# Performance work log

Measured on AMD Instinct MI355X. Metric: run time of the kernel, lower is better.

## Reference

```python
"""Two-layer hybrid decoder trunk with parallel head groups (Hymba-style) and adaLN conditioning.

Each layer is one mixer sub-layer with sandwich RMSNorm and adaLN shift/scale/gate from c:
  h   = RMSNorm_pre(x) * (1 + scale(c)) + shift(c)
  u   = h @ W_in                    (one combined projection, columns split among all head groups)
  y   = concat[FoX(8 heads), RWKV-7(4 heads), MultiPool(4 groups)] * SiLU(gate cols)
  x   = x + gate(c) * RMSNorm_post(y @ W_out)
All mixers are causal (position t reads positions <= t).

Inputs:  x (BATCH, SEQ, D_MODEL) float32, c (BATCH, D_MODEL) float32, per-layer weights stacked on a
         leading DEPTH axis.
Output:  (BATCH, SEQ, D_MODEL)
"""
import jax, jax.numpy as jnp
from jax import lax
import numpy as np

D_MODEL = 1024
BATCH = 8
SEQ = 4096
DEPTH = 2

HEAD_DIM = 64
FOX_HEADS = 8
FOX_W = FOX_HEADS * HEAD_DIM
RWKV_HEADS = 4
RWKV_W = RWKV_HEADS * HEAD_DIM
POOL_GROUPS = 4
POOL_GROUP_DIM = 64
POOL_W = POOL_GROUPS * POOL_GROUP_DIM
POOL_WINDOWS = (2, 4, 8, 16)
D_MIX = FOX_W + RWKV_W + POOL_W
RWKV_DECAY_RANK = 64
RWKV_ICL_RANK = 64
RWKV_SHIFT_W = 3 * RWKV_W + RWKV_DECAY_RANK + RWKV_ICL_RANK
Q_BLOCK = 128
NORM_EPS = 1e-6
RWKV_GN_EPS = 64e-5
DECAY_SCALE = float(np.exp(-0.5))
IN_SPLITS = (FOX_W, FOX_W, FOX_W, FOX_HEADS, RWKV_SHIFT_W, POOL_W, D_MIX)
D_IN = int(sum(IN_SPLITS))
IN_IDX = [int(i) for i in np.cumsum(IN_SPLITS)[:-1]]
RWKV_IDX = [int(i) for i in np.cumsum((RWKV_W, RWKV_W, RWKV_W, RWKV_DECAY_RANK))]


def rms_norm(z, g):
    zf = z.astype(jnp.float32)
    y = zf * lax.rsqrt(jnp.mean(zf * zf, axis=-1, keepdims=True) + NORM_EPS)
    return (y * g.astype(jnp.float32)).astype(z.dtype)


def token_shift(z):
    return jnp.pad(z, ((0, 0), (1, 0), (0, 0)))[:, :-1]


def fox_attention(q, k, v, f_logit, q_gain, k_gain, f_bias):
    """Forgetting attention: softmax(q k^T / sqrt(d) + cum[t] - cum[s]) over s <= t, 128-query blocks."""
    B, S, _ = q.shape

    def heads(z):
        return z.reshape(B, S, FOX_HEADS, HEAD_DIM).transpose(0, 2, 1, 3)

    qh = rms_norm(heads(q), q_gain).astype(jnp.float32) * (HEAD_DIM ** -0.5)
    kh = rms_norm(heads(k), k_gain).astype(jnp.float32)
    vh = heads(v).astype(jnp.float32)
    log_f = jax.nn.log_sigmoid((f_logit + f_bias).astype(jnp.float32))
    cum = jnp.cumsum(log_f, axis=1).transpose(0, 2, 1)
    outs = []
    for i in range(S // Q_BLOCK):
        q0 = i * Q_BLOCK
        L = q0 + Q_BLOCK
        s = jnp.einsum('bhqd,bhkd->bhqk', qh[:, :, q0:L], kh[:, :, :L])
        s = s + cum[:, :, q0:L, None] - cum[:, :, None, :L]
        causal = jnp.arange(L)[None, :] <= (q0 + jnp.arange(Q_BLOCK))[:, None]
        p = jax.nn.softmax(jnp.where(causal, s, -jnp.inf), axis=-1)
        outs.append(jnp.einsum('bhqk,bhkd->bhqd', p, vh[:, :, :L]))
    o = jnp.concatenate(outs, axis=2)
    return o.transpose(0, 2, 1, 3).reshape(B, S, FOX_W).astype(q.dtype)


def rwkv7_time_mix(z, mu, w0, w2, a0, a2, k_k, k_a, r_k, ln_g, ln_b):
    """RWKV-7 time mixing on the projected columns z (B,S,RWKV_SHIFT_W).
    State S (per head, N_v x N_k): S_t = S_{t-1} (diag(w_t) - kk^T (a*kk)) + v_t^T k_t ; o_t = S_t r_t."""
    B, S, _ = z.shape
    zf = z.astype(jnp.float32)
    zf = zf + (token_shift(zf) - zf) * mu.astype(jnp.float32)
    r, k, v, wd, ad = jnp.split(zf, RWKV_IDX, axis=-1)
    log_w = -DECAY_SCALE * jax.nn.sigmoid(w0 + jnp.tanh(wd) @ w2)
    a = jax.nn.sigmoid(a0 + ad @ a2)
    kk = (k * k_k).reshape(B, S, RWKV_HEADS, HEAD_DIM)
    kk = kk / jnp.maximum(jnp.linalg.norm(kk, axis=-1, keepdims=True), 1e-12)
    k = k * (1.0 + (a - 1.0) * k_a)

    def hd(t):
        return t.reshape(B, S, RWKV_HEADS, HEAD_DIM)

    rh, kh, vh, ah = hd(r), hd(k), hd(v), hd(a)
    wh = jnp.exp(hd(log_w))
    xs = tuple(t.transpose(1, 0, 2, 3) for t in (rh, wh, kh, vh, kk, ah))

    def step(state, inp):
        r_t, w_t, k_t, v_t, kk_t, a_t = inp
        sa = jnp.einsum('bhij,bhj->bhi', state, -kk_t)
        state = (state * w_t[:, :, None, :]
                 + sa[..., :, None] * (kk_t * a_t)[:, :, None, :]
                 + v_t[..., :, None] * k_t[:, :, None, :])
        return state, jnp.einsum('bhij,bhj->bhi', state, r_t)

    state0 = jnp.zeros((B, RWKV_HEADS, HEAD_DIM, HEAD_DIM), jnp.float32)
    _, o = lax.scan(step, state0, xs)
    o = o.transpose(1, 0, 2, 3)
    mean = jnp.mean(o, axis=-1, keepdims=True)
    var = jnp.mean(jnp.square(o - mean), axis=-1, keepdims=True)
    o = ((o - mean) * lax.rsqrt(var + RWKV_GN_EPS)).reshape(B, S, RWKV_W) * ln_g + ln_b
    bonus = jnp.sum(rh * kh * r_k, axis=-1, keepdims=True) * vh
    return (o + bonus.reshape(B, S, RWKV_W)).astype(z.dtype)


def trailing_mean(z, w):
    """Mean of z over positions max(0, t-w+1)..t via cumulative sums; z (B,S,C)."""
    S = z.shape[1]
    cs = jnp.pad(jnp.cumsum(z, axis=1), ((0, 0), (1, 0), (0, 0)))
    upper = cs[:, 1:]
    lower = jnp.pad(cs, ((0, 0), (w - 1, 0), (0, 0)))[:, :S]
    count = jnp.minimum(jnp.arange(S) + 1, w).astype(jnp.float32)
    return (upper - lower) / count[None, :, None]


def multiscale_pool(p, pool_w, pool_scale):
    """PoolFormer-style causal pooling: group g uses window POOL_WINDOWS[g]; (mean - token), per-group linear, per-channel scale."""
    B, S, _ = p.shape
    pf = p.astype(jnp.float32).reshape(B, S, POOL_GROUPS, POOL_GROUP_DIM)
    pooled = jnp.stack([trailing_mean(pf[:, :, g], w) - pf[:, :, g]
                        for g, w in enumerate(POOL_WINDOWS)], axis=2)
    y = jnp.einsum('bsgc,gcd->bsgd', pooled, pool_w.astype(jnp.float32))
    return (y.reshape(B, S, POOL_W) * pool_scale).astype(p.dtype)


def setup_inputs(seed: int = 0) -> dict:
    key = jax.random.key(seed)
    ks = jax.random.split(key, 24)
    nrm = lambda k, shape: jax.random.normal(k, shape, jnp.float32)
    L, D = DEPTH, D_MODEL
    return {
        "x": nrm(ks[0], (BATCH, SEQ, D)),
        "c": nrm(ks[1], (BATCH, D)),
        "ada_w": nrm(ks[2], (L, D, 3 * D)) * D ** -0.5,
        "ada_b": nrm(ks[3], (L, 3 * D)) * 0.02,
        "norm_pre": 1.0 + 0.05 * nrm(ks[4], (L, D)),
        "norm_post": 1.0 + 0.05 * nrm(ks[5], (L, D)),
        "w_in": nrm(ks[6], (L, D, D_IN)) * D ** -0.5,
        "fox_q_gain": 1.0 + 0.05 * nrm(ks[7], (L, HEAD_DIM)),
        "fox_k_gain": 1.0 + 0.05 * nrm(ks[8], (L, HEAD_DIM)),
        "fox_f_bias": 2.0 + 0.5 * nrm(ks[9], (L, FOX_HEADS)),
        "rwkv_mu": jax.random.uniform(ks[10], (L, RWKV_SHIFT_W), jnp.float32),
        "rwkv_w0": 0.5 * nrm(ks[11], (L, RWKV_W)),
        "rwkv_w2": nrm(ks[12], (L, RWKV_DECAY_RANK, RWKV_W)) * 0.1,
        "rwkv_a0": 0.1 * nrm(ks[13], (L, RWKV_W)),
        "rwkv_a2": nrm(ks[14], (L, RWKV_ICL_RANK, RWKV_W)) * 0.1,
        "rwkv_k_k": 0.85 + 0.05 * nrm(ks[15], (L, RWKV_W)),
        "rwkv_k_a": 1.0 + 0.05 * nrm(ks[16], (L, RWKV_W)),
        "rwkv_r_k": 0.1 * nrm(ks[17], (L, RWKV_HEADS, HEAD_DIM)),
        "rwkv_ln_g": 1.0 + 0.05 * nrm(ks[18], (L, RWKV_W)),
        "rwkv_ln_b": 0.02 * nrm(ks[19], (L, RWKV_W)),
        "pool_w": nrm(ks[20], (L, POOL_GROUPS, POOL_GROUP_DIM, POOL_GROUP_DIM)) * POOL_GROUP_DIM ** -0.5,
        "pool_scale": 1.0 + 0.1 * nrm(ks[21], (L, POOL_W)),
        "w_out": nrm(ks[22], (L, D_MIX, D)) * D_MIX ** -0.5,
    }


def reference(x, c, ada_w, ada_b, norm_pre, norm_post, w_in, fox_q_gain, fox_k_gain, fox_f_bias,
              rwkv_mu, rwkv_w0, rwkv_w2, rwkv_a0, rwkv_a2, rwkv_k_k, rwkv_k_a, rwkv_r_k,
              rwkv_ln_g, rwkv_ln_b, pool_w, pool_scale, w_out):
    for l in range(DEPTH):
        mod = jax.nn.silu(c) @ ada_w[l] + ada_b[l]
        shift, scale, gate = jnp.split(mod[:, None, :], 3, axis=-1)
        h = rms_norm(x, norm_pre[l]) * (1.0 + scale) + shift
        u = h @ w_in[l]
        q, k, v, f_logit, z_rwkv, p_pool, g = jnp.split(u, IN_IDX, axis=-1)
        y_fox = fox_attention(q, k, v, f_logit, fox_q_gain[l], fox_k_gain[l], fox_f_bias[l])
        y_rwkv = rwkv7_time_mix(z_rwkv, rwkv_mu[l], rwkv_w0[l], rwkv_w2[l], rwkv_a0[l], rwkv_a2[l],
                                rwkv_k_k[l], rwkv_k_a[l], rwkv_r_k[l], rwkv_ln_g[l], rwkv_ln_b[l])
        y_pool = multiscale_pool(p_pool, pool_w[l], pool_scale[l])
        y = jnp.concatenate([y_fox, y_rwkv, y_pool], axis=-1) * jax.nn.silu(g)
        x = x + gate * rms_norm(y @ w_out[l], norm_post[l])
    return x
```

## Files before the change

kernel.hip:

```cpp
#include <hip/hip_runtime.h>
#include <hip/hip_bf16.h>
#include <cstdio>
#include <cstdint>

constexpr int NB = 8, SEQ = 4096, DM = 1024, MTOK = NB * SEQ, NL = 2;
constexpr int D_IN = 3720, NU = 3840;
constexpr int UQ = 0, UK = 512, UV = 1024, UR = 1536  , UP = 2432  , UG = 2688  , UF = 3712  ;
constexpr int SQ = 0, SF = 1536, SR = 1544, SP = 2440, SG = 2696;
constexpr float C2 = 0.125f * 1.4426950408889634f;
constexpr float LOG2E = 1.4426950408889634f;
constexpr float DECAY_SCALE = 0.6065306597126334f;

typedef unsigned short bf16_t;
typedef short bf16x8 __attribute__((ext_vector_type(8)));
typedef float f32x4 __attribute__((ext_vector_type(4)));
typedef unsigned u32x4 __attribute__((ext_vector_type(4)));
typedef unsigned u32x2 __attribute__((ext_vector_type(2)));

__device__ __forceinline__ unsigned f2bf(float f) { unsigned u = __builtin_bit_cast(unsigned, f); return (u + 0x7fffu + ((u >> 16) & 1u)) >> 16; }
__device__ __forceinline__ unsigned pk2(float lo, float hi) { return f2bf(lo) | (f2bf(hi) << 16); }
__device__ __forceinline__ float bf2f(unsigned short b) { return __builtin_bit_cast(float, (unsigned)b << 16); }
__device__ __forceinline__ float bflo(unsigned w) { return __builtin_bit_cast(float, w << 16); }
__device__ __forceinline__ float bfhi(unsigned w) { return __builtin_bit_cast(float, w & 0xffff0000u); }
__device__ __forceinline__ float sigmoidf_(float x) { return 1.f / (1.f + __expf(-x)); }
// ... 570 lines not shown
  __device__ __forceinline__ bool next(int,AttnUnit&u)const{
    if(threadIdx.x==0){ *slot=__hip_atomic_fetch_add(ctr,1u,__ATOMIC_RELAXED,__HIP_MEMORY_SCOPE_AGENT); }
    __syncthreads(); const unsigned t=*slot; __syncthreads();
    if(t>=(unsigned)(BATCH*NHEAD*NQB))return false; u.qb=NQB-1-(int)(t/(BATCH*NHEAD)); u.bh=(int)(t%(BATCH*NHEAD)); return true; }
  __device__ __forceinline__ void a_ready(const AttnUnit&)const{}
  __device__ __forceinline__ void done(const AttnUnit&)const{}
};
template<class Sched,int THRL=8> __device__ __forceinline__ void attn_phase(char*lds,const AttnTensors&T,const Sched&S){
  AttnUnit u;
  for(int i=0;S.next(i,u);++i){ S.a_ready(u); attn_unit<THRL>(u.bh/NHEAD,u.bh%NHEAD,u.qb,T.Q,T.K,T.V,T.G,T.CB,T.TS,T.O,lds); S.done(u); }
}
#undef SBAR
#undef WAIT_BAR
}

__device__ __forceinline__ int src_col(int n) {
    if (n < 1024) { const int cp = n & 255; return (n & ~255) + 64 * ((cp >> 5) & 3) + 32 * (cp >> 7) + (cp & 31); }
    if (n < 1536) return n;
    if (n < UP) return n - UR + SR;
    if (n < UG) return -1;
    if (n < UF) return n - UG + SG;
    if (n < UF + 8) return n - UF + SF;
    return -2;
}
__device__ __forceinline__ void phase_weights(const Params& p, unsigned char* lds) {
    float (*tile)[65] = (float (*)[65])lds;
    const int tid = otid();
    constexpr int T_IN = (NU / 64) * (DM / 64), T_OUT = (DM / 64) * (DM / 64), PER_L = T_IN + T_OUT;
    for (int it = blockIdx.x; it < NL * PER_L; it += gridDim.x) {
        const int l = it / PER_L; int r = it % PER_L;
        if (r < T_IN) {
            const int nt = r / (DM / 64), kt = r % (DM / 64), n0 = nt * 64, k0 = kt * 64;
            const float* W = p.w_in + (size_t)l * DM * D_IN;
            for (int e = tid; e < 64 * 64; e += NTHREADS) {
                const int kk = e >> 6, nn = e & 63, n = n0 + nn, sc = src_col(n);
                float v = 0.f;
                if (sc >= 0) v = W[(size_t)(k0 + kk) * D_IN + sc];
                else if (sc == -1) {
                    const int g = (n - UP) >> 6, d = (n - UP) & 63;
                    const float* pw = p.pool_w + ((size_t)l * 4 + g) * 64 * 64;
                    const float* wr = W + (size_t)(k0 + kk) * D_IN + SP + g * 64;
                    float s = 0.f;
                    for (int cc = 0; cc < 64; ++cc) s += wr[cc] * pw[cc * 64 + d];
                    v = s;
                }
                tile[kk][nn] = v;
            }
            __syncthreads();
            bf16_t* WT = (bf16_t*)(p.ws + WS_WT) + (size_t)l * NU * DM;
            for (int e = tid; e < 64 * 32; e += NTHREADS) {
                const int nn = e >> 5, kp = (e & 31) * 2;
                *(unsigned*)(WT + (size_t)(n0 + nn) * DM + k0 + kp) = pk2(tile[kp][nn], tile[kp + 1][nn]);
            }
            __syncthreads();
        } else {
            r -= T_IN;
            const int nt = r / (DM / 64), kt = r % (DM / 64), n0 = nt * 64, k0 = kt * 64;
            const float* W = p.w_out + (size_t)l * DM * DM;
            for (int e = tid; e < 64 * 64; e += NTHREADS) { const int kk = e >> 6, nn = e & 63; tile[kk][nn] = W[(size_t)(k0 + kk) * DM + n0 + nn]; }
            __syncthreads();
            bf16_t* WOT = (bf16_t*)(p.ws + WS_WOT) + (size_t)l * DM * DM;
            for (int e = tid; e < 64 * 32; e += NTHREADS) {
                const int nn = e >> 5, kp = (e & 31) * 2;
                *(unsigned*)(WOT + (size_t)(n0 + nn) * DM + k0 + kp) = pk2(tile[kp][nn], tile[kp + 1][nn]);
            }
            __syncthreads();
        }
    }
}

__device__ __forceinline__ void phase_mod(const Params& p, unsigned char* lds) {
    float (*sc)[DM] = (float (*)[DM])lds;
    float (*red)[NB][64] = (float (*)[NB][64])(lds + 32768);
    const int tid = otid();
    if ((int)blockIdx.x >= NL * 48) return;
    for (int e = tid; e < NB * DM; e += NTHREADS) sc[e / DM][e % DM] = siluf_(p.c[e]);
    __syncthreads();
    float* mod = (float*)(p.ws + WS_MOD);
    const int kg = tid >> 6, cl = tid & 63;
    for (int it = blockIdx.x; it < NL * 48; it += gridDim.x) {
        const int l = it / 48, n = (it % 48) * 64 + cl;
        const float* W = p.ada_w + (size_t)l * DM * 3072 + n;
        float acc[NB];
#pragma unroll
        for (int b = 0; b < NB; ++b) acc[b] = 0.f;
#pragma unroll 8
        for (int k = kg * 128; k < kg * 128 + 128; ++k) {
            const float w = W[(size_t)k * 3072];
#pragma unroll
            for (int b = 0; b < NB; ++b) acc[b] += sc[b][k] * w;
        }
#pragma unroll
        for (int b = 0; b < NB; ++b) red[kg][b][cl] = acc[b];
        __syncthreads();
        {
            const int b = tid >> 6;
            float s = p.ada_b[l * 3072 + n];
#pragma unroll
            for (int g = 0; g < 8; ++g) s += red[g][b][cl];
            mod[((size_t)l * NB + b) * 3072 + n] = s;
        }
        __syncthreads();
    }
}

__device__ __forceinline__ void row_h_store(const f32x4 (&v)[4], float rinv, const float* npre, const float* mod_lb, bf16_t* xnrow, int lane) {
#pragma unroll
    for (int j = 0; j < 4; ++j) {
        const int c = j * 256 + lane * 4;
        const f32x4 g = *(const f32x4*)(npre + c), sh = *(const f32x4*)(mod_lb + c), scl = *(const f32x4*)(mod_lb + 1024 + c);
        f32x4 h;
#pragma unroll
        for (int i = 0; i < 4; ++i) h[i] = v[j][i] * rinv * g[i] * (1.f + scl[i]) + sh[i];
        u32x2 w; w.x = pk2(h[0], h[1]); w.y = pk2(h[2], h[3]);
        *(u32x2*)(xnrow + c) = w;
    }
}
__device__ __forceinline__ void phase_rows(const Params& p, int mode, int l) {
    const int tid = otid(), lane = tid & 63, wv = tid >> 6;
    const int gw = blockIdx.x * 8 + wv, ngw = gridDim.x * 8;
    const float* mod = (const float*)(p.ws + WS_MOD);
    bf16_t* XN = (bf16_t*)(p.ws + WS_XN);
    const bf16_t* Z = (const bf16_t*)(p.ws + WS_Z);
    for (int m = gw; m < MTOK; m += ngw) {
        const int b = m / SEQ;
        f32x4 v[4];
        if (mode == 0) {
#pragma unroll
            for (int j = 0; j < 4; ++j) v[j] = *(const f32x4*)(p.x + (size_t)m * DM + j * 256 + lane * 4);
            float s = 0.f;
#pragma unroll
            for (int j = 0; j < 4; ++j) s += v[j][0] * v[j][0] + v[j][1] * v[j][1] + v[j][2] * v[j][2] + v[j][3] * v[j][3];
            const float rinv = rsqrtf(wave_sum(s) * (1.f / DM) + 1e-6f);
            row_h_store(v, rinv, p.norm_pre, mod + ((size_t)0 * NB + b) * 3072, XN + (size_t)m * DM, lane);
        } else {
            f32x4 z[4];
#pragma unroll
            for (int j = 0; j < 4; ++j) { const u32x2 zw = *(const u32x2*)(Z + (size_t)m * DM + j * 256 + lane * 4); z[j] = (f32x4){bflo(zw.x), bfhi(zw.x), bflo(zw.y), bfhi(zw.y)}; }
            float s = 0.f;
#pragma unroll
            for (int j = 0; j < 4; ++j) s += z[j][0] * z[j][0] + z[j][1] * z[j][1] + z[j][2] * z[j][2] + z[j][3] * z[j][3];
            const float rz = rsqrtf(wave_sum(s) * (1.f / DM) + 1e-6f);
            const float* xold = (l == 0) ? p.x : p.out;
            const float* mod_lb = mod + ((size_t)l * NB + b) * 3072;
            float s2 = 0.f;
#pragma unroll
            for (int j = 0; j < 4; ++j) {
                const int c = j * 256 + lane * 4;
                const f32x4 xo = *(const f32x4*)(xold + (size_t)m * DM + c), gp = *(const f32x4*)(p.norm_post + l * DM + c), gt = *(const f32x4*)(mod_lb + 2048 + c);
#pragma unroll
                for (int i = 0; i < 4; ++i) { v[j][i] = xo[i] + gt[i] * (z[j][i] * rz * gp[i]); s2 += v[j][i] * v[j][i]; }
                *(f32x4*)(p.out + (size_t)m * DM + c) = v[j];
            }
            if (l + 1 < NL) {
                const float rinv = rsqrtf(wave_sum(s2) * (1.f / DM) + 1e-6f);
                row_h_store(v, rinv, p.norm_pre + (l + 1) * DM, mod + ((size_t)(l + 1) * NB + b) * 3072, XN + (size_t)m * DM, lane);
            }
        }
    }
}

template <int MODE>
__device__ __forceinline__ void phase_gemm_simple(unsigned char* lds, const bf16_t* A, const bf16_t* Bt, void* Cout, int M, int N, int K, const float* qg, const float* kg) {
    bf16_t (*As)[40] = (bf16_t (*)[40])lds;
    bf16_t (*Bs)[40] = (bf16_t (*)[40])(lds + 128 * 40 * 2);
    const int tid = otid(), lane = tid & 63, wv = tid >> 6;
    const int ntn = N / 64, ntm = M / 128;
    for (int it = blockIdx.x; it < ntm * ntn; it += gridDim.x) {
        const int tm = it / ntn, tn = it % ntn, m0 = tm * 128, n0 = tn * 64;
        f32x4 acc[4];
#pragma unroll
        for (int n = 0; n < 4; ++n) acc[n] = (f32x4){0.f, 0.f, 0.f, 0.f};
        for (int k0 = 0; k0 < K; k0 += 32) {
            {
                const int r = tid >> 2, ch = tid & 3;
                *(u32x4*)(&As[r][ch * 8]) = *(const u32x4*)(A + (size_t)(m0 + r) * K + k0 + ch * 8);
                if (tid < 256) *(u32x4*)(&Bs[r][ch * 8]) = *(const u32x4*)(Bt + (size_t)(n0 + r) * K + k0 + ch * 8);
            }
            __syncthreads();
            const bf16x8 a = *(const bf16x8*)(&As[wv * 16 + (lane & 15)][(lane >> 4) * 8]);
#pragma unroll
            for (int n = 0; n < 4; ++n) {
                const bf16x8 b = *(const bf16x8*)(&Bs[n * 16 + (lane & 15)][(lane >> 4) * 8]);
                acc[n] = __builtin_amdgcn_mfma_f32_16x16x32_bf16(a, b, acc[n], 0, 0, 0);
            }
            __syncthreads();
        }
        if (MODE == 0) {
            bf16_t* C = (bf16_t*)Cout;
            float scale[4] = {1.f, 1.f, 1.f, 1.f};
            float gain[4] = {1.f, 1.f, 1.f, 1.f};
            if (n0 < 1024) {
#pragma unroll
                for (int r = 0; r < 4; ++r) {
                    float s = acc[0][r] * acc[0][r] + acc[1][r] * acc[1][r] + acc[2][r] * acc[2][r] + acc[3][r] * acc[3][r];
                    s += __shfl_xor(s, 1); s += __shfl_xor(s, 2); s += __shfl_xor(s, 4); s += __shfl_xor(s, 8);
                    scale[r] = rsqrtf(s * (1.f / 64.f) + 1e-6f) * (n0 < 512 ? C2 : 1.f);
                }
#pragma unroll
                for (int n = 0; n < 4; ++n) gain[n] = (n0 < 512 ? qg : kg)[n * 16 + (lane & 15)];
            }
#pragma unroll
            for (int n = 0; n < 4; ++n)
#pragma unroll
                for (int r = 0; r < 4; ++r)
                    C[(size_t)(m0 + wv * 16 + (lane >> 4) * 4 + r) * N + n0 + n * 16 + (lane & 15)] = (bf16_t)f2bf(acc[n][r] * scale[r] * gain[n]);
        } else {
            float* C = (float*)Cout;
#pragma unroll
            for (int n = 0; n < 4; ++n)
#pragma unroll
                for (int r = 0; r < 4; ++r) C[(size_t)(m0 + wv * 16 + (lane >> 4) * 4 + r) * N + n0 + n * 16 + (lane & 15)] = acc[n][r];
        }
    }
}

__device__ __forceinline__ void phase_cum(const Params& p, int l, unsigned char* lds) {
    float (*wtot)[8] = (float (*)[8])lds;
    const int tid = otid(), lane = tid & 63, wv = tid >> 6;
    const bf16_t* U = (const bf16_t*)(p.ws + WS_U);
    float* CB = (float*)(p.ws + WS_CB);
    for (int b = blockIdx.x; b < NB; b += gridDim.x) {
        float pre[8][8];
        float run[8];
#pragma unroll
        for (int h = 0; h < 8; ++h) run[h] = 0.f;
#pragma unroll
        for (int i = 0; i < 8; ++i) {
            const u32x4 w = *(const u32x4*)(U + (size_t)(b * SEQ + tid * 8 + i) * NU + UF);
            float f[8] = {bflo(w.x), bfhi(w.x), bflo(w.y), bfhi(w.y), bflo(w.z), bfhi(w.z), bflo(w.w), bfhi(w.w)};
#pragma unroll
            for (int h = 0; h < 8; ++h) {
                const float xx = f[h] + p.f_bias[l * 8 + h];
                const float ls = fminf(xx, 0.f) - __logf(1.f + __expf(-fabsf(xx)));
                run[h] += -ls * LOG2E;
                pre[i][h] = run[h];
            }
        }
        float exc[8];
#pragma unroll
        for (int h = 0; h < 8; ++h) {
            float v = run[h];
#pragma unroll
            for (int o = 1; o < 64; o <<= 1) { const float t = __shfl_up(v, o); if (lane >= o) v += t; }
            if (lane == 63) wtot[wv][h] = v;
            exc[h] = v - run[h];
        }
        __syncthreads();
#pragma unroll
        for (int h = 0; h < 8; ++h) { float base = 0.f; for (int w2 = 0; w2 < wv; ++w2) base += wtot[w2][h]; exc[h] += base; }
#pragma unroll
        for (int h = 0; h < 8; ++h)
#pragma unroll
            for (int i = 0; i < 8; ++i) CB[((size_t)b * 8 + h) * SEQ + tid * 8 + i] = exc[h] + pre[i][h];
        float* cbe = (float*)(lds + 256);
        float* cbq0 = cbe + 512;
#pragma unroll
        for (int h = 0; h < 8; ++h) { if ((tid & 7) == 7) cbe[h * 64 + (tid >> 3)] = exc[h] + pre[7][h]; if ((tid & 31) == 0) cbq0[h * 16 + (tid >> 5)] = exc[h] + pre[0][h]; }
        __syncthreads();
        {
            float gq = fabsf(p.q_gain[l * 64 + lane]), gk = fabsf(p.k_gain[l * 64 + lane]);
#pragma unroll
            for (int o = 1; o < 64; o <<= 1) { gq = fmaxf(gq, __shfl_xor(gq, o)); gk = fmaxf(gk, __shfl_xor(gk, o)); }
            const float dskip = 2.f * 1.02f * (64.f * C2) * gq * gk + 52.f;
            int* TS = (int*)(p.ws + WS_TS);
            for (int it = wv; it < 8 * 16; it += 8) {
                const int h = it >> 4, qb = it & 15, nt = 4 * qb + 4;
                const bool pr = (lane < nt) && (cbe[h * 64 + lane] < cbq0[h * 16 + qb] - dskip);
                int ts = __popcll(__ballot(pr));
                ts &= ~1; ts = ts < nt - 4 ? ts : nt - 4;
                if (lane == 0) TS[(b * 8 + h) * 16 + qb] = ts;
            }
        }
        __syncthreads();
    }
}

typedef _Float16 h8 __attribute__((ext_vector_type(8)));
typedef _Float16 h4 __attribute__((ext_vector_type(4)));
typedef float f32x2 __attribute__((ext_vector_type(2)));
template <int CTRL> __device__ __forceinline__ float dpp_add(float x) {
    const int y = __builtin_amdgcn_update_dpp(0, __builtin_bit_cast(int, x), CTRL, 0xF, 0xF, true);
    return x + __builtin_bit_cast(float, y);
}
__device__ __forceinline__ float row16_sum(float x) {
    x = dpp_add<0xB1>(x); x = dpp_add<0x4E>(x); x = dpp_add<0x141>(x); x = dpp_add<0x140>(x); return x;
}
__device__ __forceinline__ float wave_sum_fast(float x) {
    x = row16_sum(x);
    { const unsigned xi = __builtin_bit_cast(unsigned, x); auto rr = __builtin_amdgcn_permlane16_swap(xi, xi, false, false); const unsigned r0 = rr[0], r1 = rr[1]; x = __builtin_bit_cast(float, r0) + __builtin_bit_cast(float, r1); }
    { const unsigned xi = __builtin_bit_cast(unsigned, x); auto rr = __builtin_amdgcn_permlane32_swap(xi, xi, false, false); const unsigned r0 = rr[0], r1 = rr[1]; x = __builtin_bit_cast(float, r0) + __builtin_bit_cast(float, r1); }
    return x;
}
__device__ __forceinline__ f32x4 mma_nt16(f32x4 acc, const LAS unsigned char* A, int pa, const LAS unsigned char* Bt, int pb, int K, int lane) {
    const LAS unsigned char* ap = A + (lane & 15) * pa + (lane >> 4) * 16;
    const LAS unsigned char* bp = Bt + (lane & 15) * pb + (lane >> 4) * 16;
#pragma unroll
    for (int k = 0; k < K; k += 32) {
        const bf16x8 a = *(const LAS bf16x8*)(ap + 2 * k), b = *(const LAS bf16x8*)(bp + 2 * k);
        acc = __builtin_amdgcn_mfma_f32_16x16x32_bf16(a, b, acc, 0, 0, 0);
    }
    return acc;
}
constexpr int CK_W2T = 0, CK_A2T = 9216, CK_XW = 18432, CK_XA = 23040, CK_SWF = 27648, CK_SAF = 35968, CK_TOT = 44288, CK_EGL = 46336;
constexpr int CK_KT = 46592, CK_RT = 51200, CK_BH = 55808, CK_KH = 60416, CK_RHS = 65024, CK_VT = 81920, CK_BBT = 87040, CK_KBT = 92160, CK_LF = 97280;
constexpr int CK_AAK = 101888, CK_AQB = 104448, CK_AQK = 107008, CK_W1T = 109568, CK_W2N = 114688, CK_OUT = 119808;
constexpr int P72 = 144, P40 = 80, PSF = 65 * 4, PRHS = 132 * 4, PLF = 36 * 4;
__device__ __forceinline__ float fsigmoid(float x) { return __builtin_amdgcn_rcpf(1.f + __expf(-x)); }
__device__ __forceinline__ float ftanh(float x) { return 1.f - 2.f * __builtin_amdgcn_rcpf(1.f + __expf(2.f * x)); }
typedef float f32x2c __attribute__((ext_vector_type(2))); typedef __bf16 bf16x2c __attribute__((ext_vector_type(2)));
__device__ __forceinline__ unsigned cvtpk(float lo, float hi) { const f32x2c v = {lo, hi}; const bf16x2c b = __builtin_convertvector(v, bf16x2c); return __builtin_bit_cast(unsigned, b); }
__device__ __forceinline__ bf16_t cvt1(float x) { return (bf16_t)(cvtpk(x, x) & 0xffffu); }
__device__ __forceinline__ void phase_rwkv_chunk(const Params& p, int l, unsigned char* lds_) {
    LAS unsigned char* lds = (LAS unsigned char*)lds_;
    const int tid = otid(), lane = tid & 63, wv = __builtin_amdgcn_readfirstlane(tid >> 6);
    const int h = (int)blockIdx.x & 3, c = h * 64 + lane;
    const bf16_t* U = (const bf16_t*)(p.ws + WS_U);
    float* BON = (float*)(p.ws + WS_BON);
    unsigned char* CHK = p.ws + WS_CHK;
    for (int e = tid; e < 2 * 64 * 64; e += NTHREADS) {
        const int which = e >> 12, k = (e >> 6) & 63, cc = e & 63;
        const float v = (which ? p.a2 : p.w2)[((size_t)l * 64 + k) * 256 + h * 64 + cc];
        *(LAS bf16_t*)(lds + (which ? CK_A2T : CK_W2T) + cc * P72 + k * 2) = cvt1(v);
    }
    const float mur = p.mu[l * 896 + c], muk = p.mu[l * 896 + 256 + c], muv = p.mu[l * 896 + 512 + c], muw = p.mu[l * 896 + 768 + lane], mua = p.mu[l * 896 + 832 + lane];
    const float w0c = p.w0[l * 256 + c], a0c = p.a0[l * 256 + c], kkc = p.k_k[l * 256 + c], kac = p.k_a[l * 256 + c], rkc = p.r_k[l * 256 + c];
    const int fr = lane & 15, fq = lane >> 4;
    unsigned short xr[5], xk[5], xv[5], xw_[5], xa_[5];
#define CK_LOAD(qq) do { const int b_ = (qq) / NCHK, ch_ = (qq) % NCHK; const bf16_t* ub = U + ((size_t)b_ * SEQ + ch_ * 32 + 4 * wv) * NU + UR; const bool first_ = (ch_ == 0 && wv == 0); \
        _Pragma("unroll") for (int u = 0; u < 5; ++u) { const bf16_t* q_ = ub + (ptrdiff_t)(u - 1 + ((u == 0 && first_) ? 1 : 0)) * NU; \
            xr[u] = q_[c]; xk[u] = q_[256 + c]; xv[u] = q_[512 + c]; xw_[u] = q_[768 + lane]; xa_[u] = q_[832 + lane]; } } while (0)
    if (((int)blockIdx.x >> 2) < NB * NCHK) CK_LOAD((int)blockIdx.x >> 2);
    for (int q = (int)blockIdx.x >> 2; q < NB * NCHK; q += (int)gridDim.x >> 2) {
        const int b = q / NCHK, ch = q % NCHK;
        int lz_ = 0; asm volatile("" : "+v"(lz_)); LAS unsigned char* L_ = lds + lz_;
        const size_t m0 = (size_t)b * SEQ + ch * 32;
        float rl[4], kl[4], vl[4];
        {
            const bool first = (ch == 0 && wv == 0);
#pragma unroll
            for (int u = 0; u < 4; ++u) {
                const float pz = (u == 0 && first) ? 0.f : 1.f;
                const float rc = bf2f(xr[u + 1]), kc = bf2f(xk[u + 1]), vc = bf2f(xv[u + 1]), wc = bf2f(xw_[u + 1]), ac = bf2f(xa_[u + 1]);
                rl[u] = rc + (bf2f(xr[u]) * pz - rc) * mur; kl[u] = kc + (bf2f(xk[u]) * pz - kc) * muk; vl[u] = vc + (bf2f(xv[u]) * pz - vc) * muv;
                const float wl = wc + (bf2f(xw_[u]) * pz - wc) * muw, al = ac + (bf2f(xa_[u]) * pz - ac) * mua;
                const int t = 4 * wv + u;
                *(LAS bf16_t*)(L_ + CK_XW + t * P72 + lane * 2) = cvt1(ftanh(wl));
                *(LAS bf16_t*)(L_ + CK_XA + t * P72 + lane * 2) = cvt1(al);
            }
            const int qn = q + ((int)gridDim.x >> 2);
            if (qn < NB * NCHK) CK_LOAD(qn);
        }
        __syncthreads();
        {
            const int mi = wv >> 2, tr = (wv >> 1) & 1;
#pragma unroll
            for (int i = 0; i < 2; ++i) {
                const int tc = 2 * (wv & 1) + i;
                f32x4 acc = {0.f, 0.f, 0.f, 0.f};
                acc = mma_nt16(acc, L_ + (mi ? CK_XA : CK_XW) + 16 * tr * P72, P72, L_ + (mi ? CK_A2T : CK_W2T) + 16 * tc * P72, P72, 64, lane);
#pragma unroll
                for (int r = 0; r < 4; ++r) *(LAS float*)(L_ + (mi ? CK_SAF : CK_SWF) + (16 * tr + 4 * fq + r) * PSF + (16 * tc + fr) * 4) = acc[r];
            }
        }
        __syncthreads();
        float lw[4], kkv[4], ktv[4], bbv[4], gl[4];
        {
            float run = 0.f;
#pragma unroll
            for (int u = 0; u < 4; ++u) {
                const int t = 4 * wv + u;
                const float sw = *(const LAS float*)(L_ + CK_SWF + t * PSF + lane * 4) + w0c, sa = *(const LAS float*)(L_ + CK_SAF + t * PSF + lane * 4) + a0c;
                lw[u] = -DECAY_SCALE * fsigmoid(sw);
                const float a = fsigmoid(sa);
                const float kx = kl[u] * kkc;
                kkv[u] = kx * __builtin_amdgcn_rsqf(fmaxf(wave_sum_fast(kx * kx), 1e-24f));
                ktv[u] = kl[u] * (1.f + (a - 1.f) * kac); bbv[u] = kkv[u] * a;
                const float bs = wave_sum_fast(rl[u] * ktv[u] * rkc);
                if (lane == 0) BON[(m0 + t) * 4 + h] = bs;
                run += lw[u]; gl[u] = run;
            }
            *(LAS float*)(L_ + CK_TOT + (wv * 64 + lane) * 4) = run;
        }
        __syncthreads();
        {
            float off = 0.f, tot = 0.f;
#pragma unroll
            for (int g = 0; g < 8; ++g) { const float x = *(const LAS float*)(L_ + CK_TOT + (g * 64 + lane) * 4); tot += x; off += (g < wv) ? x : 0.f; }
            const float etot = __expf(tot);
            if (wv == 0) *(LAS float*)(L_ + CK_EGL + lane * 4) = etot;
            float bbe[4], kte[4];
#pragma unroll
            for (int u = 0; u < 4; ++u) {
                const int t = 4 * wv + u;
                const float G = off + gl[u];
                const float e1 = __expf(G - lw[u]), e2 = __expf(G), inv = __builtin_amdgcn_rcpf(e2), el = etot * inv;
                const float ktl = kkv[u] * e1;
                *(LAS bf16_t*)(L_ + CK_KT + t * P72 + lane * 2) = cvt1(ktl);
                *(LAS float*)(L_ + CK_RHS + t * PRHS + lane * 4) = ktl;
                *(LAS bf16_t*)(L_ + CK_RT + t * P72 + lane * 2) = cvt1(rl[u] * e2);
                *(LAS bf16_t*)(L_ + CK_BH + t * P72 + lane * 2) = cvt1(bbv[u] * inv);
                *(LAS bf16_t*)(L_ + CK_KH + t * P72 + lane * 2) = cvt1(ktv[u] * inv);
                bbe[u] = bbv[u] * el; kte[u] = ktv[u] * el;
            }
            *(LAS u32x2*)(L_ + CK_VT + lane * P40 + wv * 8) = (u32x2){cvtpk(vl[0], vl[1]), cvtpk(vl[2], vl[3])};
            *(LAS u32x2*)(L_ + CK_BBT + lane * P40 + wv * 8) = (u32x2){cvtpk(bbe[0], bbe[1]), cvtpk(bbe[2], bbe[3])};
            *(LAS u32x2*)(L_ + CK_KBT + lane * P40 + wv * 8) = (u32x2){cvtpk(kte[0], kte[1]), cvtpk(kte[2], kte[3])};
        }
        __syncthreads();
        {
            const int mi = wv >> 1, tr = wv & 1;
            const LAS unsigned char* A = L_ + ((mi < 2) ? CK_KT : CK_RT) + 16 * tr * P72;
            const LAS unsigned char* Bm = L_ + ((mi & 1) ? CK_KH : CK_BH);
#pragma unroll
            for (int tc = 0; tc < 2; ++tc) {
                f32x4 acc = {0.f, 0.f, 0.f, 0.f};
                acc = mma_nt16(acc, A, P72, Bm + 16 * tc * P72, P72, 64, lane);
#pragma unroll
                for (int r = 0; r < 4; ++r) {
                    const int t = 16 * tr + 4 * fq + r, s_ = 16 * tc + fr;
                    const float x = (mi < 2 ? (s_ < t) : (s_ <= t)) ? acc[r] : 0.f;
                    if (mi == 0) *(LAS float*)(L_ + CK_LF + s_ * PLF + (((t & 3) << 3) + (t >> 2)) * 4) = x;
                    else *(LAS bf16_t*)(L_ + (mi == 1 ? CK_AAK : (mi == 2 ? CK_AQB : CK_AQK)) + t * P40 + s_ * 2) = cvt1(x);
                }
            }
        }
        __syncthreads();
        {
            const int tr = wv >> 2, ic = wv & 3;
            f32x4 acc = {0.f, 0.f, 0.f, 0.f};
            acc = mma_nt16(acc, L_ + CK_AAK + 16 * tr * P40, P40, L_ + CK_VT + 16 * ic * P40, P40, 32, lane);
#pragma unroll
            for (int r = 0; r < 4; ++r) *(LAS float*)(L_ + CK_RHS + (16 * tr + 4 * fq + r) * PRHS + (64 + 16 * ic + fr) * 4) = acc[r];
        }
        __syncthreads();
        {
            const int col = tid >> 2, pq = tid & 3;
            float acc[8];
#pragma unroll
            for (int i = 0; i < 8; ++i) acc[i] = *(const LAS float*)(L_ + CK_RHS + (4 * i + pq) * PRHS + col * 4);
            const LAS unsigned char* lp = L_ + CK_LF + pq * 32;
#pragma unroll
            for (int s_ = 0; s_ < 31; ++s_) {
                const f32x4 l0 = *(const LAS f32x4*)(lp + s_ * PLF), l1 = *(const LAS f32x4*)(lp + s_ * PLF + 16);
                const int xi_ = __builtin_bit_cast(int, acc[s_ >> 2]); int src;
                switch (s_ & 3) { case 0: src = __builtin_amdgcn_update_dpp(0, xi_, 0x00, 0xF, 0xF, true); break; case 1: src = __builtin_amdgcn_update_dpp(0, xi_, 0x55, 0xF, 0xF, true); break;
                                  case 2: src = __builtin_amdgcn_update_dpp(0, xi_, 0xAA, 0xF, 0xF, true); break; default: src = __builtin_amdgcn_update_dpp(0, xi_, 0xFF, 0xF, 0xF, true); break; }
                const float ws = __builtin_bit_cast(float, src);
#pragma unroll
                for (int i = 0; i < 4; ++i) { acc[i] -= l0[i] * ws; acc[4 + i] -= l1[i] * ws; }
                if ((s_ & 7) == 7) asm volatile("" ::: "memory");
            }
            LAS unsigned char* dst = L_ + (col < 64 ? CK_W1T : CK_W2N) + (col & 63) * P40;
#pragma unroll
            for (int i = 0; i < 8; ++i) *(LAS bf16_t*)(dst + (4 * i + pq) * 2) = cvt1(-acc[i]);
        }
        __syncthreads();
        {
            {
                const int tr = wv >> 2, cc = wv & 3;
                f32x4 acc;
#pragma unroll
                for (int r = 0; r < 4; ++r) acc[r] = bf2f(*(const LAS bf16_t*)(L_ + CK_RT + (16 * tr + 4 * fq + r) * P72 + (16 * cc + fr) * 2));
                acc = mma_nt16(acc, L_ + CK_AQB + 16 * tr * P40, P40, L_ + CK_W1T + 16 * cc * P40, P40, 32, lane);
#pragma unroll
                for (int r = 0; r < 4; ++r) *(LAS bf16_t*)(L_ + CK_OUT + (16 * tr + 4 * fq + r) * 128 + (16 * cc + fr) * 2) = cvt1(acc[r]);
                f32x4 ac2 = {0.f, 0.f, 0.f, 0.f};
                ac2 = mma_nt16(ac2, L_ + CK_AQK + 16 * tr * P40, P40, L_ + CK_VT + 16 * cc * P40, P40, 32, lane);
                ac2 = mma_nt16(ac2, L_ + CK_AQB + 16 * tr * P40, P40, L_ + CK_W2N + 16 * cc * P40, P40, 32, lane);
#pragma unroll
                for (int r = 0; r < 4; ++r) *(LAS bf16_t*)(L_ + CK_OUT + 4096 + (16 * tr + 4 * fq + r) * 128 + (16 * cc + fr) * 2) = cvt1(ac2[r]);
            }
#pragma unroll
            for (int i = 0; i < 2; ++i) {
                const int tl = 2 * wv + i, rr = tl >> 2, cc = tl & 3;
                f32x4 acc = {0.f, 0.f, 0.f, 0.f};
                acc = mma_nt16(acc, L_ + CK_BBT + 16 * rr * P40, P40, L_ + CK_W1T + 16 * cc * P40, P40, 32, lane);
#pragma unroll
                for (int r = 0; r < 4; ++r) { const int jp = 16 * rr + 4 * fq + r, j = 16 * cc + fr;
                    const float x = acc[r] + ((jp == j) ? *(const LAS float*)(L_ + CK_EGL + j * 4) : 0.f);
                    *(LAS bf16_t*)(L_ + CK_OUT + 8192 + jp * 128 + j * 2) = cvt1(x); }
                f32x4 ac2 = {0.f, 0.f, 0.f, 0.f};
                ac2 = mma_nt16(ac2, L_ + CK_VT + 16 * rr * P40, P40, L_ + CK_KBT + 16 * cc * P40, P40, 32, lane);
                ac2 = mma_nt16(ac2, L_ + CK_W2N + 16 * rr * P40, P40, L_ + CK_BBT + 16 * cc * P40, P40, 32, lane);
#pragma unroll
                for (int r = 0; r < 4; ++r) *(LAS bf16_t*)(L_ + CK_OUT + 16384 + (16 * rr + 4 * fq + r) * 128 + (16 * cc + fr) * 2) = cvt1(ac2[r]);
            }
        }
        __syncthreads();
        {
            unsigned char* dst = CHK + ((size_t)(b * 4 + h) * NCHK + ch) * CHK_B;
#pragma unroll
            for (int i = 0; i < 3; ++i) *(u32x4*)(dst + (i * NTHREADS + tid) * 16) = *(const LAS u32x4*)(L_ + CK_OUT + (i * NTHREADS + tid) * 16);
        }
        __syncthreads();
    }
}

#undef CK_LOAD
__device__ __forceinline__ void glds16g(const void* gsrc, unsigned lds_dst) { unsigned keep;
    asm volatile("s_mov_b32 %0, m0\n\ts_mov_b32 m0, %2\n\ts_nop 0\n\tglobal_load_lds_dwordx4 %1, off\n\ts_mov_b32 m0, %0" : "=&s"(keep) : "v"(gsrc), "s"(lds_dst) : "memory"); }
constexpr int CN_NBUF = 5, CN_RING = 0, CN_SB = CN_NBUF * CHK_B;
__device__ __forceinline__ void phase_rwkv_chain(const Params& p, unsigned char* lds_, int bh) {
    LAS unsigned char* lds = (LAS unsigned char*)lds_;
    const int tid = otid(), lane = tid & 63, wv = __builtin_amdgcn_readfirstlane(tid >> 6);
    const int fr = lane & 15, fq = lane >> 4, b = bh >> 2, h = bh & 3;
    const unsigned char* rec = p.ws + WS_CHK + (size_t)bh * NCHK * CHK_B;
    float* O32 = (float*)(p.ws + WS_O32);
    const unsigned lds0 = (unsigned)(size_t)lds;
#define CN_DMA(cc) do { const unsigned char* g = rec + (size_t)(cc) * CHK_B + tid * 16; const unsigned d = (unsigned)__builtin_amdgcn_readfirstlane((int)(lds0 + CN_RING + ((cc) % CN_NBUF) * CHK_B + wv * 1024)); \
        glds16g(g, d); glds16g(g + 8192, d + 8192); glds16g(g + 16384, d + 16384); } while (0)
    for (int e = tid; e < 2 * 64 * 72 / 2; e += NTHREADS) *(LAS unsigned*)(lds + CN_SB + e * 4) = 0u;
    CN_DMA(0); CN_DMA(1); CN_DMA(2); CN_DMA(3);
    asm volatile("s_waitcnt vmcnt(0) lgkmcnt(0)\n\ts_barrier" ::: "memory");
#pragma unroll 1
    for (int cc = 0; cc < NCHK; ++cc) {
        if (cc + 4 < NCHK) CN_DMA(cc + 4);
        int lz_ = 0; asm volatile("" : "+v"(lz_)); LAS unsigned char* L_ = lds + lz_;
        const LAS unsigned char* R = L_ + CN_RING + (cc % CN_NBUF) * CHK_B;
        const LAS unsigned char* Sc = L_ + CN_SB + (cc & 1) * (64 * P72);
        LAS unsigned char* Sn = L_ + CN_SB + ((cc + 1) & 1) * (64 * P72);
        {
            const int tr = wv >> 2, ic = wv & 3;
            f32x4 acc;
#pragma unroll
            for (int r = 0; r < 4; ++r) acc[r] = bf2f(*(const LAS bf16_t*)(R + 4096 + (16 * tr + 4 * fq + r) * 128 + (16 * ic + fr) * 2));
            acc = mma_nt16(acc, R + 16 * tr * 128, 128, Sc + 16 * ic * P72, P72, 64, lane);
            float* op = O32 + ((size_t)b * SEQ + cc * 32 + 16 * tr + 4 * fq) * 256 + h * 64 + 16 * ic + fr;
#pragma unroll
            for (int r = 0; r < 4; ++r) op[(size_t)r * 256] = acc[r];
        }
#pragma unroll
        for (int i = 0; i < 2; ++i) {
            const int tl = 2 * wv + i, ir = tl >> 2, jc = tl & 3;
            f32x4 acc;
#pragma unroll
            for (int r = 0; r < 4; ++r) acc[r] = bf2f(*(const LAS bf16_t*)(R + 16384 + (16 * ir + 4 * fq + r) * 128 + (16 * jc + fr) * 2));
            acc = mma_nt16(acc, Sc + 16 * ir * P72, P72, R + 8192 + 16 * jc * 128, 128, 64, lane);
#pragma unroll
            for (int r = 0; r < 4; ++r) *(LAS bf16_t*)(Sn + (16 * ir + 4 * fq + r) * P72 + (16 * jc + fr) * 2) = (bf16_t)f2bf(acc[r]);
        }
        if (cc + 4 < NCHK) asm volatile("s_waitcnt vmcnt(9) lgkmcnt(0)\n\ts_barrier" ::: "memory");
        else asm volatile("s_waitcnt vmcnt(0) lgkmcnt(0)\n\ts_barrier" ::: "memory");
    }
#undef CN_DMA
}

__device__ __forceinline__ void phase_rwkv_fin(const Params& p, int l) {
    const int tid = otid(), lane = tid & 63, wv = tid >> 6;
    const bf16_t* U = (const bf16_t*)(p.ws + WS_U);
    const float* O32 = (const float*)(p.ws + WS_O32); const float* BON = (const float*)(p.ws + WS_BON);
    bf16_t* Y = (bf16_t*)(p.ws + WS_Y);
    const int ngw = gridDim.x * 8;
    for (int m2 = blockIdx.x * 8 + wv; m2 < MTOK / 2; m2 += ngw) {
        float o[8], vc[8], vp[8], g[8], bn[8];
#pragma unroll
        for (int k = 0; k < 8; ++k) {
            const int m = 2 * m2 + (k >> 2), h = k & 3, c = h * 64 + lane;
            const bool has_prev = (m % SEQ) != 0;
            o[k] = O32[(size_t)m * 256 + c];
            vc[k] = bf2f(U[(size_t)m * NU + UR + 512 + c]);
            vp[k] = has_prev ? bf2f(U[(size_t)(m - 1) * NU + UR + 512 + c]) : 0.f;
            g[k] = bf2f(U[(size_t)m * NU + UG + 512 + c]);
            bn[k] = BON[(size_t)m * 4 + h];
        }
#pragma unroll
        for (int k = 0; k < 8; ++k) {
            const int m = 2 * m2 + (k >> 2), h = k & 3, c = h * 64 + lane;
            const float mean = wave_sum_fast(o[k]) * (1.f / 64.f);
            const float dv = o[k] - mean;
            const float var = wave_sum_fast(dv * dv) * (1.f / 64.f);
            const float v = vc[k] + (vp[k] - vc[k]) * p.mu[l * 896 + 512 + c];
            const float on = dv * rsqrtf(var + 64e-5f) * p.ln_g[l * 256 + c] + p.ln_b[l * 256 + c] + bn[k] * v;
            Y[(size_t)m * DM + 512 + c] = (bf16_t)f2bf(on * g[k] * __builtin_amdgcn_rcpf(1.f + __expf(-g[k])));
        }
    }
}

template <int W> __device__ __forceinline__ void pool_item(const bf16_t* up, bf16_t* yp, int t0, float scl) {
    unsigned short xc[16], xp[W - 1], gg[16];
#pragma unroll
    for (int i = 0; i < 16; ++i) { xc[i] = up[(size_t)i * NU]; gg[i] = up[(size_t)i * NU + (UG + 768 - UP)]; }
#pragma unroll
    for (int d = 1; d < W; ++d) xp[d - 1] = (t0 - d >= 0) ? up[-(ptrdiff_t)d * NU] : (unsigned short)0;
    float s = 0.f;
#pragma unroll
    for (int d = 1; d < W; ++d) s += bf2f(xp[d - 1]);
#pragma unroll
    for (int i = 0; i < 16; ++i) {
        const int t = t0 + i;
        const float cur = bf2f(xc[i]);
        s += cur;
        const int cnt = (t + 1 < W) ? t + 1 : W;
        const float yv = (s * __builtin_amdgcn_rcpf((float)cnt) - cur) * scl;
        const float gv = bf2f(gg[i]);
        yp[(size_t)i * DM] = (bf16_t)f2bf(yv * gv * __builtin_amdgcn_rcpf(1.f + __expf(-gv)));
        const int k = i - W + 1;
        s -= (k >= 0) ? bf2f(xc[k >= 0 ? k : 0]) : bf2f(xp[k < 0 ? -k - 1 : 0]);
    }
}
__device__ __forceinline__ void phase_pool(const Params& p, int l) {
    const bf16_t* U = (const bf16_t*)(p.ws + WS_U);
    bf16_t* Y = (bf16_t*)(p.ws + WS_Y);
    const int tid = otid(), c = tid & 255, sub = tid >> 8, g = __builtin_amdgcn_readfirstlane(c >> 6);
    const float scl = p.pool_scale[l * 256 + c];
    for (int it = blockIdx.x * 2 + sub; it < MTOK / 16; it += gridDim.x * 2) {
        const int m0 = it * 16, t0 = m0 % SEQ;
        const bf16_t* up = U + (size_t)m0 * NU + UP + c;
        bf16_t* yp = Y + (size_t)m0 * DM + 768 + c;
        if (g == 0) pool_item<2>(up, yp, t0, scl); else if (g == 1) pool_item<4>(up, yp, t0, scl); else if (g == 2) pool_item<8>(up, yp, t0, scl); else pool_item<16>(up, yp, t0, scl);
    }
}

__global__ void __launch_bounds__(NTHREADS, 2) mega_fwd(Params p) {
    extern __shared__ __attribute__((aligned(16))) unsigned char lds[];
    volatile LAS unsigned* MISC = (volatile LAS unsigned*)((LAS unsigned char*)lds + MISC_OFF);
    if (threadIdx.x < 32) MISC[threadIdx.x] = 0u;
    __syncthreads();
    XcdBarrier bar = xcd_barrier_post((unsigned*)(p.ws + WS_CTL) + CW_BAR, MISC + 8);
#define GRID_BAR() do { XcdBarrier b_ = bar; unsigned* bp_ = (unsigned*)(p.ws + WS_CTL) + CW_BAR; asm volatile("" : "+s"(bp_)); b_.bar = bp_; xcd_barrier(b_); } while (0)
    bf16_t* XN = (bf16_t*)(p.ws + WS_XN); bf16_t* Y = (bf16_t*)(p.ws + WS_Y); bf16_t* U = (bf16_t*)(p.ws + WS_U); bf16_t* Z = (bf16_t*)(p.ws + WS_Z);

    phase_weights(p, lds);
    phase_mod(p, lds);
    GRID_BAR();
    phase_rows(p, 0, 0);
    GRID_BAR();
#pragma unroll 1
    for (int l = 0; l < NL; ++l) {
        const bf16_t* WT = (const bf16_t*)(p.ws + WS_WT) + (size_t)l * NU * DM;
        const bf16_t* WOT = (const bf16_t*)(p.ws + WS_WOT) + (size_t)l * DM * DM;
        {
            pg8::Gemm g{XN, WT, MTOK, NU, DM}; pg8::StaticOrder S; S.init(MTOK, NU, (int)gridDim.x, (int)blockIdx.x);
            pg8::EpiU E{U, p.q_gain + l * 64, p.k_gain + l * 64, NU};
            pg8::gemm_phase<pg8::EpiU, pg8::StaticOrder, true, true>((LAS unsigned char*)lds, g, S, E);
        }
        GRID_BAR();
        phase_cum(p, l, lds);
        phase_rwkv_chunk(p, l, lds);
        phase_pool(p, l);
        GRID_BAR();
        if (blockIdx.x < NB * 4) phase_rwkv_chain(p, lds, (int)blockIdx.x);
        {
            const attn_body::AttnTensors AT{(const attn_body::bf16*)(U + UQ), (const attn_body::bf16*)(U + UK), (const attn_body::bf16*)(U + UV), (const attn_body::bf16*)(U + UG),
                                            (const float*)(p.ws + WS_CB), (const int*)(p.ws + WS_TS), (attn_body::bf16*)Y};
            const attn_body::QueueOrder S{(unsigned*)(p.ws + WS_CTL) + CW_ATTQ + l * 64, MISC + 16};
            attn_body::attn_phase<attn_body::QueueOrder>((char*)lds, AT, S);
        }
        GRID_BAR();
        phase_rwkv_fin(p, l);
        GRID_BAR();
        {
            pg8::Gemm g{Y, WOT, MTOK, DM, DM}; pg8::StaticOrder S; S.init(MTOK, DM, (int)gridDim.x, (int)blockIdx.x);
            pg8::EpiB16 E{Z, DM};
            pg8::gemm_phase<pg8::EpiB16, pg8::StaticOrder, true, true>((LAS unsigned char*)lds, g, S, E);
        }
        GRID_BAR();
        phase_rows(p, 1, l);
        if (l + 1 < NL) GRID_BAR();
    }
}

extern "C" void kernel_launch(void* const* d_in, const int* in_sizes, int n_in, void* d_out, int out_size, void* d_ws, size_t ws_size, hipStream_t stream) {
    static int grid = 0;
    if (grid == 0) {
        if (n_in != 23 || ws_size < WS_END) { fprintf(stderr, "kernel_launch: unexpected n_in %d / ws_size %zu\n", n_in, ws_size); grid = -1; return; }
        int dev = 0, cus = 0, per_cu = 0;
        if (hipGetDevice(&dev) != hipSuccess || hipDeviceGetAttribute(&cus, hipDeviceAttributeMultiprocessorCount, dev) != hipSuccess) { grid = -1; return; }
        if (hipFuncSetAttribute((const void*)mega_fwd, hipFuncAttributeMaxDynamicSharedMemorySize, LDS_BYTES) != hipSuccess) { fprintf(stderr, "kernel_launch: hipFuncSetAttribute failed\n"); grid = -1; return; }
        if (hipOccupancyMaxActiveBlocksPerMultiprocessor(&per_cu, (const void*)mega_fwd, NTHREADS, LDS_BYTES) != hipSuccess || per_cu < 1) { fprintf(stderr, "kernel_launch: occupancy query failed (%d)\n", per_cu); grid = -1; return; }
        grid = cus;
        if (grid <= NB * 8) { fprintf(stderr, "kernel_launch: grid %d too small\n", grid); grid = -1; return; }
    }
    if (grid < 0) return;
    (void)hipMemsetAsync((char*)d_ws + WS_CTL, 0, CTL_ZERO_BYTES, stream);
    Params p{};
    const float** f = (const float**)&p;
    for (int i = 0; i < 23; ++i) f[i] = (const float*)d_in[i];
    p.out = (float*)d_out; p.ws = (unsigned char*)d_ws;
    void* args[] = {&p};
    hipError_t e = hipLaunchCooperativeKernel((const void*)mega_fwd, dim3(grid), dim3(NTHREADS), args, LDS_BYTES, stream);
    if (e != hipSuccess) fprintf(stderr, "cooperative launch failed: %s (grid %d)\n", hipGetErrorString(e), grid);
}
```

Measured before the change: 1.669 ms.

## Swizzle and fragment-pack RWKV chunk records to cut LDS bank conflicts in chain

The chunk phase now writes its output matrices to the record either XOR-swizzled by row (the A-operand blocks) or directly in MFMA accumulator fragment order (the bias blocks). The chain phase can then read initial accumulators with a single vector LDS load and use a swizzle-aware MFMA operand loader. The chain also computes the state update before the output product, issues the next chunk's DMA after compute instead of before it, and drops a trailing barrier in the chunk loop. These changes target LDS bank conflicts and scalar bf16 loads on the serial chain path. They add swizzle address math and a layout contract between the two phases, and removing the barrier relies on the next iteration's syncs to protect the output buffer.

```diff
diff --git a/kernel.hip b/kernel.hip
--- a/kernel.hip
+++ b/kernel.hip
@@ -896,6 +896,17 @@
     }
     return acc;
 }
+template <bool SA, bool SB>
+__device__ __forceinline__ f32x4 mma_nt16s(f32x4 acc, const LAS unsigned char* A, int pa, const LAS unsigned char* Bt, int pb, int K, int lane) {
+    const int r = lane & 15, q = lane >> 4;
+#pragma unroll
+    for (int k = 0; k < K; k += 32) {
+        const int ck = (k >> 3) + q;
+        const bf16x8 a = *(const LAS bf16x8*)(A + r * pa + ((SA ? (ck ^ (r & 7)) : ck) << 4)), b = *(const LAS bf16x8*)(Bt + r * pb + ((SB ? (ck ^ (r & 7)) : ck) << 4));
+        acc = __builtin_amdgcn_mfma_f32_16x16x32_bf16(a, b, acc, 0, 0, 0);
+    }
+    return acc;
+}
 constexpr int CK_W2T = 0, CK_A2T = 9216, CK_XW = 18432, CK_XA = 23040, CK_SWF = 27648, CK_SAF = 35968, CK_TOT = 44288, CK_EGL = 46336;
 constexpr int CK_KT = 46592, CK_RT = 51200, CK_BH = 55808, CK_KH = 60416, CK_RHS = 65024, CK_VT = 81920, CK_BBT = 87040, CK_KBT = 92160, CK_LF = 97280;
 constexpr int CK_AAK = 101888, CK_AQB = 104448, CK_AQK = 107008, CK_W1T = 109568, CK_W2N = 114688, CK_OUT = 119808;
@@ -1058,12 +1069,11 @@
                 for (int r = 0; r < 4; ++r) acc[r] = bf2f(*(const LAS bf16_t*)(L_ + CK_RT + (16 * tr + 4 * fq + r) * P72 + (16 * cc + fr) * 2));
                 acc = mma_nt16(acc, L_ + CK_AQB + 16 * tr * P40, P40, L_ + CK_W1T + 16 * cc * P40, P40, 32, lane);
 #pragma unroll
-                for (int r = 0; r < 4; ++r) *(LAS bf16_t*)(L_ + CK_OUT + (16 * tr + 4 * fq + r) * 128 + (16 * cc + fr) * 2) = cvt1(acc[r]);
+                for (int r = 0; r < 4; ++r) { const int t_ = 16 * tr + 4 * fq + r, j_ = 16 * cc + fr; *(LAS bf16_t*)(L_ + CK_OUT + t_ * 128 + ((((j_ >> 3) ^ (t_ & 7)) << 4) | ((j_ & 7) << 1))) = cvt1(acc[r]); }
                 f32x4 ac2 = {0.f, 0.f, 0.f, 0.f};
                 ac2 = mma_nt16(ac2, L_ + CK_AQK + 16 * tr * P40, P40, L_ + CK_VT + 16 * cc * P40, P40, 32, lane);
                 ac2 = mma_nt16(ac2, L_ + CK_AQB + 16 * tr * P40, P40, L_ + CK_W2N + 16 * cc * P40, P40, 32, lane);
-#pragma unroll
-                for (int r = 0; r < 4; ++r) *(LAS bf16_t*)(L_ + CK_OUT + 4096 + (16 * tr + 4 * fq + r) * 128 + (16 * cc + fr) * 2) = cvt1(ac2[r]);
+                *(LAS u32x2*)(L_ + CK_OUT + 4096 + (tr * 4 + cc) * 512 + lane * 8) = (u32x2){cvtpk(ac2[0], ac2[1]), cvtpk(ac2[2], ac2[3])};
             }
 #pragma unroll
             for (int i = 0; i < 2; ++i) {
@@ -1073,12 +1083,11 @@
 #pragma unroll
                 for (int r = 0; r < 4; ++r) { const int jp = 16 * rr + 4 * fq + r, j = 16 * cc + fr;
                     const float x = acc[r] + ((jp == j) ? *(const LAS float*)(L_ + CK_EGL + j * 4) : 0.f);
-                    *(LAS bf16_t*)(L_ + CK_OUT + 8192 + jp * 128 + j * 2) = cvt1(x); }
+                    *(LAS bf16_t*)(L_ + CK_OUT + 8192 + jp * 128 + ((((j >> 3) ^ (jp & 7)) << 4) | ((j & 7) << 1))) = cvt1(x); }
                 f32x4 ac2 = {0.f, 0.f, 0.f, 0.f};
                 ac2 = mma_nt16(ac2, L_ + CK_VT + 16 * rr * P40, P40, L_ + CK_KBT + 16 * cc * P40, P40, 32, lane);
                 ac2 = mma_nt16(ac2, L_ + CK_W2N + 16 * rr * P40, P40, L_ + CK_BBT + 16 * cc * P40, P40, 32, lane);
-#pragma unroll
-                for (int r = 0; r < 4; ++r) *(LAS bf16_t*)(L_ + CK_OUT + 16384 + (16 * rr + 4 * fq + r) * 128 + (16 * cc + fr) * 2) = cvt1(ac2[r]);
+                *(LAS u32x2*)(L_ + CK_OUT + 16384 + tl * 512 + lane * 8) = (u32x2){cvtpk(ac2[0], ac2[1]), cvtpk(ac2[2], ac2[3])};
             }
         }
         __syncthreads();
@@ -1087,7 +1096,6 @@
 #pragma unroll
             for (int i = 0; i < 3; ++i) *(u32x4*)(dst + (i * NTHREADS + tid) * 16) = *(const LAS u32x4*)(L_ + CK_OUT + (i * NTHREADS + tid) * 16);
         }
-        __syncthreads();
     }
 }
 
@@ -1109,31 +1117,32 @@
     asm volatile("s_waitcnt vmcnt(0) lgkmcnt(0)\n\ts_barrier" ::: "memory");
 #pragma unroll 1
     for (int cc = 0; cc < NCHK; ++cc) {
-        if (cc + 4 < NCHK) CN_DMA(cc + 4);
         int lz_ = 0; asm volatile("" : "+v"(lz_)); LAS unsigned char* L_ = lds + lz_;
         const LAS unsigned char* R = L_ + CN_RING + (cc % CN_NBUF) * CHK_B;
         const LAS unsigned char* Sc = L_ + CN_SB + (cc & 1) * (64 * P72);
         LAS unsigned char* Sn = L_ + CN_SB + ((cc + 1) & 1) * (64 * P72);
         {
+            f32x4 acc[2];
+#pragma unroll
+            for (int i = 0; i < 2; ++i) { const u32x2 nm = *(const LAS u32x2*)(R + 16384 + (2 * wv + i) * 512 + lane * 8); acc[i] = (f32x4){bflo(nm.x), bfhi(nm.x), bflo(nm.y), bfhi(nm.y)}; }
+#pragma unroll
+            for (int i = 0; i < 2; ++i) { const int tl = 2 * wv + i, ir = tl >> 2, jc = tl & 3;
+                acc[i] = mma_nt16s<false, true>(acc[i], Sc + 16 * ir * P72, P72, R + 8192 + 16 * jc * 128, 128, 64, lane); }
+#pragma unroll
+            for (int i = 0; i < 2; ++i) { const int tl = 2 * wv + i, ir = tl >> 2, jc = tl & 3;
+#pragma unroll
+                for (int r = 0; r < 4; ++r) *(LAS bf16_t*)(Sn + (16 * ir + 4 * fq + r) * P72 + (16 * jc + fr) * 2) = cvt1(acc[i][r]); }
+        }
+        {
             const int tr = wv >> 2, ic = wv & 3;
-            f32x4 acc;
-#pragma unroll
-            for (int r = 0; r < 4; ++r) acc[r] = bf2f(*(const LAS bf16_t*)(R + 4096 + (16 * tr + 4 * fq + r) * 128 + (16 * ic + fr) * 2));
-            acc = mma_nt16(acc, R + 16 * tr * 128, 128, Sc + 16 * ic * P72, P72, 64, lane);
+            const u32x2 oh = *(const LAS u32x2*)(R + 4096 + wv * 512 + lane * 8);
+            f32x4 acc = {bflo(oh.x), bfhi(oh.x), bflo(oh.y), bfhi(oh.y)};
+            acc = mma_nt16s<true, false>(acc, R + 16 * tr * 128, 128, Sc + 16 * ic * P72, P72, 64, lane);
             float* op = O32 + ((size_t)b * SEQ + cc * 32 + 16 * tr + 4 * fq) * 256 + h * 64 + 16 * ic + fr;
 #pragma unroll
             for (int r = 0; r < 4; ++r) op[(size_t)r * 256] = acc[r];
         }
-#pragma unroll
-        for (int i = 0; i < 2; ++i) {
-            const int tl = 2 * wv + i, ir = tl >> 2, jc = tl & 3;
-            f32x4 acc;
-#pragma unroll
-            for (int r = 0; r < 4; ++r) acc[r] = bf2f(*(const LAS bf16_t*)(R + 16384 + (16 * ir + 4 * fq + r) * 128 + (16 * jc + fr) * 2));
-            acc = mma_nt16(acc, Sc + 16 * ir * P72, P72, R + 8192 + 16 * jc * 128, 128, 64, lane);
-#pragma unroll
-            for (int r = 0; r < 4; ++r) *(LAS bf16_t*)(Sn + (16 * ir + 4 * fq + r) * P72 + (16 * jc + fr) * 2) = (bf16_t)f2bf(acc[r]);
-        }
+        if (cc + 4 < NCHK) CN_DMA(cc + 4);
         if (cc + 4 < NCHK) asm volatile("s_waitcnt vmcnt(9) lgkmcnt(0)\n\ts_barrier" ::: "memory");
         else asm volatile("s_waitcnt vmcnt(0) lgkmcnt(0)\n\ts_barrier" ::: "memory");
     }
```

New measurement: 1.614 ms. 3.3% less time.
